# Performance work log

Hardware: AMD Instinct MI355X
Metric: run time of the kernel (lower is better)

## Reference

```python
"""Hybrid streaming-encoder trunk layer (Hymba-style parallel head groups).

Each layer splits its mixing width (= D_MODEL) into two head groups that read the
same residual-stream input x (the post-normalised stream):
  group A: differential attention, 4 heads, block-causal chunk mask (CHUNK=64), rotary q/k
  group B: gMLP spatial gating, 4 channel groups, causal lower-triangular 128x128
           position mixing inside 128-position chunks
One combined input projection feeds both groups. The group outputs are concatenated
and passed through one output projection. DeepNorm post-LayerNorm follows, then a gated
MLP with a causal depthwise width-3 convolution on the gate branch, then DeepNorm
post-LayerNorm again.

Inputs: x (BATCH, SEQ, D_MODEL) float32 plus per-layer parameters stacked on a
leading DEPTH axis. Output: (BATCH, SEQ, D_MODEL).
"""
import math
import jax, jax.numpy as jnp
from jax import lax

D_MODEL = 1024
BATCH = 4
SEQ = 8192
DEPTH = 1

CHUNK = 64
Q_BLOCK = 128
ATT_WIDTH = D_MODEL // 2
N_DIFF_HEADS = 4
DIFF_HEAD_DIM = ATT_WIDTH // (2 * N_DIFF_HEADS)
GMLP_WIDTH = D_MODEL - ATT_WIDTH
N_GMLP_GROUPS = 4
GMLP_GROUP_DIM = GMLP_WIDTH // N_GMLP_GROUPS
GMLP_CHUNK = 128
IN_WIDTH = 3 * ATT_WIDTH + 2 * GMLP_WIDTH
D_FF = 2816
CONV_WIDTH = 3
ROPE_THETA = 10000.0
LN_EPS = 1e-5
DEEPNORM_ALPHA = (2 * DEPTH) ** 0.25
DEEPNORM_BETA = (8 * DEPTH) ** -0.25


def layer_norm(x, g, b):
    xf = x.astype(jnp.float32)
    mu = jnp.mean(xf, axis=-1, keepdims=True)
    var = jnp.mean(jnp.square(xf - mu), axis=-1, keepdims=True)
    y = (xf - mu) * lax.rsqrt(var + LN_EPS) * g.astype(jnp.float32) + b.astype(jnp.float32)
    return y.astype(x.dtype)


def rms_norm(x, g):
    xf = x.astype(jnp.float32)
    y = xf * lax.rsqrt(jnp.mean(jnp.square(xf), axis=-1, keepdims=True) + LN_EPS) * g.astype(jnp.float32)
    return y.astype(x.dtype)


def rope_tables(seq_len):
    pos = jnp.arange(seq_len, dtype=jnp.float32)
    inv_freq = 1.0 / (ROPE_THETA ** (jnp.arange(0, DIFF_HEAD_DIM, 2, dtype=jnp.float32) / DIFF_HEAD_DIM))
    ang = pos[:, None] * inv_freq[None, :]
    ang = jnp.concatenate([ang, ang], axis=-1)
    return jnp.cos(ang), jnp.sin(ang)


def apply_rope(t, cos, sin):
    half = DIFF_HEAD_DIM // 2
    t1, t2 = t[..., :half], t[..., half:]
    rot = jnp.concatenate([-t2, t1], axis=-1)
    out = t.astype(jnp.float32) * cos[None, :, None, :] + rot.astype(jnp.float32) * sin[None, :, None, :]
    return out.astype(t.dtype)


def diff_attention(q, k, v, lam, cos, sin):
    """q, k: (B, S, 2H, dh); v: (B, S, H, 2dh) -> (B, S, H, 2dh). Block-causal chunk mask."""
    B, S = q.shape[0], q.shape[1]
    n_blk = S // Q_BLOCK
    q = apply_rope(q, cos, sin) * (DIFF_HEAD_DIM ** -0.5)
    k = apply_rope(k, cos, sin)
    q_blocks = q.reshape(B, n_blk, Q_BLOCK, 2 * N_DIFF_HEADS, DIFF_HEAD_DIM).transpose(1, 0, 3, 2, 4)
    kt = k.transpose(0, 2, 1, 3)
    vt = v.transpose(0, 2, 1, 3)
    k_chunk = jnp.arange(S, dtype=jnp.int32) // CHUNK
    q_chunk = k_chunk.reshape(n_blk, Q_BLOCK)

    def one_block(args):
        q_blk, qc = args
        s = jnp.einsum('bhqd,bhkd->bhqk', q_blk, kt, preferred_element_type=jnp.float32)
        mask = k_chunk[None, :] <= qc[:, None]
        p = jax.nn.softmax(jnp.where(mask, s, -jnp.inf), axis=-1)
        p = p.reshape(B, N_DIFF_HEADS, 2, Q_BLOCK, S)
        a = (p[:, :, 0] - lam * p[:, :, 1]).astype(vt.dtype)
        return jnp.einsum('bhqk,bhkd->bhqd', a, vt)

    o = lax.map(one_block, (q_blocks, q_chunk))
    return o.transpose(1, 0, 3, 2, 4).reshape(B, S, N_DIFF_HEADS, 2 * DIFF_HEAD_DIM)


def spatial_gating(z, ln_g, ln_b, w_s, b_s):
    """gMLP spatial gating. z: (B, S, 2*GMLP_WIDTH) after GELU -> (B, S, GMLP_WIDTH)."""
    B, S = z.shape[0], z.shape[1]
    n_c = S // GMLP_CHUNK
    u, vg = z[..., :GMLP_WIDTH], z[..., GMLP_WIDTH:]
    vg = vg.reshape(B, S, N_GMLP_GROUPS, GMLP_GROUP_DIM)
    vg = layer_norm(vg, ln_g.reshape(N_GMLP_GROUPS, GMLP_GROUP_DIM), ln_b.reshape(N_GMLP_GROUPS, GMLP_GROUP_DIM))
    vg = vg.reshape(B, n_c, GMLP_CHUNK, N_GMLP_GROUPS, GMLP_GROUP_DIM)
    w_causal = jnp.tril(w_s)
    gate = jnp.einsum('gts,bcsgd->bctgd', w_causal, vg) + b_s.T[None, None, :, :, None]
    u = u.reshape(B, n_c, GMLP_CHUNK, N_GMLP_GROUPS, GMLP_GROUP_DIM)
    return (u * gate).reshape(B, S, GMLP_WIDTH)


def causal_dwconv(h, w, b):
    S = h.shape[1]
    hp = jnp.pad(h, ((0, 0), (CONV_WIDTH - 1, 0), (0, 0)))
    y = b
    for j in range(CONV_WIDTH):
        y = y + w[j] * hp[:, j:j + S]
    return y


def setup_inputs(seed: int = 0) -> dict:
    key = jax.random.key(seed)
    ks = jax.random.split(key, 24)
    f32 = jnp.float32
    nrm = lambda k, shape, scale: jax.random.normal(k, shape, f32) * scale
    L = DEPTH
    return {
        "x": jax.random.normal(ks[0], (BATCH, SEQ, D_MODEL), f32),
        "w_in": nrm(ks[1], (L, D_MODEL, IN_WIDTH), D_MODEL ** -0.5),
        "lambda_q1": nrm(ks[2], (L, DIFF_HEAD_DIM), 0.1),
        "lambda_k1": nrm(ks[3], (L, DIFF_HEAD_DIM), 0.1),
        "lambda_q2": nrm(ks[4], (L, DIFF_HEAD_DIM), 0.1),
        "lambda_k2": nrm(ks[5], (L, DIFF_HEAD_DIM), 0.1),
        "subln_g": 1.0 + nrm(ks[6], (L, 2 * DIFF_HEAD_DIM), 0.02),
        "gmlp_ln_g": 1.0 + nrm(ks[7], (L, GMLP_WIDTH), 0.02),
        "gmlp_ln_b": nrm(ks[8], (L, GMLP_WIDTH), 0.02),
        "w_spatial": nrm(ks[9], (L, N_GMLP_GROUPS, GMLP_CHUNK, GMLP_CHUNK), GMLP_CHUNK ** -0.5),
        "b_spatial": 1.0 + nrm(ks[10], (L, N_GMLP_GROUPS, GMLP_CHUNK), 0.02),
        "w_out": nrm(ks[11], (L, D_MODEL, D_MODEL), D_MODEL ** -0.5 * DEEPNORM_BETA),
        "ln1_g": 1.0 + nrm(ks[12], (L, D_MODEL), 0.02),
        "ln1_b": nrm(ks[13], (L, D_MODEL), 0.02),
        "w_gate": nrm(ks[14], (L, D_MODEL, D_FF), D_MODEL ** -0.5),
        "w_up": nrm(ks[15], (L, D_MODEL, D_FF), D_MODEL ** -0.5),
        "conv_w": nrm(ks[16], (L, CONV_WIDTH, D_FF), CONV_WIDTH ** -0.5),
        "conv_b": nrm(ks[17], (L, D_FF), 0.02),
        "w_down": nrm(ks[18], (L, D_FF, D_MODEL), D_FF ** -0.5 * DEEPNORM_BETA),
        "ln2_g": 1.0 + nrm(ks[19], (L, D_MODEL), 0.02),
        "ln2_b": nrm(ks[20], (L, D_MODEL), 0.02),
    }


def reference(x, w_in, lambda_q1, lambda_k1, lambda_q2, lambda_k2, subln_g, gmlp_ln_g, gmlp_ln_b,
              w_spatial, b_spatial, w_out, ln1_g, ln1_b, w_gate, w_up, conv_w, conv_b, w_down,
              ln2_g, ln2_b):
    B, S, _ = x.shape
    cos, sin = rope_tables(S)
    for l in range(DEPTH):
        lambda_init = 0.8 - 0.6 * math.exp(-0.3 * l)
        h = jnp.einsum('bsd,de->bse', x, w_in[l])
        qa = h[..., :ATT_WIDTH].reshape(B, S, 2 * N_DIFF_HEADS, DIFF_HEAD_DIM)
        ka = h[..., ATT_WIDTH:2 * ATT_WIDTH].reshape(B, S, 2 * N_DIFF_HEADS, DIFF_HEAD_DIM)
        va = h[..., 2 * ATT_WIDTH:3 * ATT_WIDTH].reshape(B, S, N_DIFF_HEADS, 2 * DIFF_HEAD_DIM)
        zb = h[..., 3 * ATT_WIDTH:]

        lam = (jnp.exp(jnp.sum(lambda_q1[l].astype(jnp.float32) * lambda_k1[l].astype(jnp.float32)))
               - jnp.exp(jnp.sum(lambda_q2[l].astype(jnp.float32) * lambda_k2[l].astype(jnp.float32)))
               + lambda_init)
        oa = diff_attention(qa, ka, va, lam, cos, sin)
        oa = (rms_norm(oa, subln_g[l]) * (1.0 - lambda_init)).reshape(B, S, ATT_WIDTH)

        ob = spatial_gating(jax.nn.gelu(zb, approximate=False), gmlp_ln_g[l], gmlp_ln_b[l],
                            w_spatial[l], b_spatial[l])

        mix = jnp.einsum('bse,ed->bsd', jnp.concatenate([oa, ob], axis=-1), w_out[l])
        x = layer_norm(DEEPNORM_ALPHA * x + mix, ln1_g[l], ln1_b[l])

        g = jnp.einsum('bsd,df->bsf', x, w_gate[l])
        up = jnp.einsum('bsd,df->bsf', x, w_up[l])
        g = causal_dwconv(g, conv_w[l], conv_b[l])
        f = jnp.einsum('bsf,fd->bsd', jax.nn.silu(g) * up, w_down[l])
        x = layer_norm(DEEPNORM_ALPHA * x + f, ln2_g[l], ln2_b[l])
    return x
```

## Files before the change

kernel.hip:

```cpp
#include <hip/hip_runtime.h>
#include <hip/hip_cooperative_groups.h>
#include <cstdio>
#include <cstdint>
namespace cg = cooperative_groups;
namespace pg8 {
#define PG8_LAS __attribute__((address_space(3)))
typedef unsigned short bf16_t;
typedef short bf16x8 __attribute__((ext_vector_type(8)));
typedef float f32x4 __attribute__((ext_vector_type(4)));
typedef unsigned u32x4 __attribute__((ext_vector_type(4)));
constexpr int BM = 256, BK = 64, HALF = 128, HTB = HALF * BK * 2  , STAGE_BYTES = 8 * HTB, NXCD = 8, WGM = 8;

__host__ __device__ __forceinline__ int lds_byte(int r, int c) { const int st = (r >> 4) * 2 + (c >> 5), rr = r & 15, cc = c & 31, ob = rr * 64 + cc * 2; return st * 1024 + (ob ^ (((ob >> 9) & 1) << 5)); }
__host__ __device__ __forceinline__ void stage_rc(int b, int& R, int& C) { const int st = b / 1024, sb = b % 1024, swz = sb ^ (((sb >> 9) & 1) << 5); R = (st >> 1) * 16 + swz / 64; C = (st & 1) * 32 + (swz % 64) / 2; }
__host__ __device__ __forceinline__ int perm32(int rho) { const int n = rho >> 4, i = rho & 15; return 8 * (i >> 2) + 4 * n + (i & 3); }

struct Unit { int pm, pn; };
struct Gemm { const bf16_t* A; const bf16_t* Bt; int M, N, K; };

struct StaticOrder {
    int nM, nN, nwg, G, c;
    __host__ __device__ void init(int M, int N, int G_, int c_) { nM = M / BM; nN = N / BM; nwg = nM * nN; G = G_; c = c_; }
    __host__ __device__ bool next(int i, Unit& u) const {
        const long L = (long)i * G + c; if (L >= nwg) return false;
// ... 9 lines not shown
typedef float f32x2 __attribute__((ext_vector_type(2)));
__device__ __forceinline__ f32x2 gelu_pk(f32x2 v) {
    const f32x2 av = __builtin_elementwise_abs(v), d = av * 0.2316418882f + 1.0f;
    f32x2 t; t.x = __builtin_amdgcn_rcpf(d.x); t.y = __builtin_amdgcn_rcpf(d.y);
    f32x2 q = t * 0.5307027145f + (-0.7265760135f); q = q * t + 0.7107068705f; q = q * t + (-0.142248368f); q = q * t + 0.127414796f; q = q * t;
    const f32x2 s = (v * v) * (-0.72134752044f);
    f32x2 e; e.x = __builtin_amdgcn_exp2f(s.x); e.y = __builtin_amdgcn_exp2f(s.y);
    const f32x2 m = v * (q * e), r = v - m;
    f32x2 o; o.x = v.x < 0.f ? m.x : r.x; o.y = v.y < 0.f ? m.y : r.y; return o;
}
template <class Epi, class Sched, bool ALIGN_EPI = false, bool SP2 = false>
__device__ __forceinline__ void gemm_phase(PG8_LAS unsigned char* lds, const Gemm g, const Sched& S, const Epi& E) {
    const int tid = threadIdx.x, wid = __builtin_amdgcn_readfirstlane(tid >> 6), lane = tid & 63, wr = wid >> 2, wc = wid & 3, fr = lane & 15, fq = lane >> 4;
    const int K = g.K, nt = K / BK;
    unsigned voffA[2], voffB[2];
#pragma unroll
    for (int i = 0; i < 2; ++i) { int R, C; stage_rc(tid * 16 + i * 8192, R, C); const int Rb = Epi::PERM ? ((R & ~31) + perm32(R & 31)) : R;
        voffA[i] = (unsigned)(R * K + C) * 2u; voffB[i] = (unsigned)(Rb * K + C) * 2u; }
    const size_t kstep = (size_t)(BK * 2);
    const size_t hstep = (size_t)HALF * K * 2;
    const size_t tstep = 2 * hstep;
    const unsigned ldsw = (unsigned)wid * 1024u;
    const int aoff = lds_byte(wr * 64 + fr, fq * 8), boff = lds_byte(wc * 32 + fr, fq * 8);
#define PG8_SA(b, h) (((b) * 2 + (h)) * HTB)
#define PG8_SB(b, h) ((4 + (b) * 2 + (h)) * HTB)
#define PG8_STAGE(bufoff, gbase, voff) do { _Pragma("unroll") for (int _i = 0; _i < 2; ++_i) \
        __builtin_amdgcn_global_load_lds((const unsigned*)((const char*)(gbase) + (voff)[_i]), (PG8_LAS unsigned*)(lds + (bufoff) + ldsw + _i * 8192), 16, 0, 0); } while (0)
#define PG8_LDA(dst, b, h) do { _Pragma("unroll") for (int m = 0; m < 4; ++m) _Pragma("unroll") for (int k = 0; k < 2; ++k) dst[m][k] = *(const PG8_LAS bf16x8*)(lds + PG8_SA(b, h) + aoff + m * 2048 + k * 1024); } while (0)
#define PG8_LDB(dst, b, h) do { _Pragma("unroll") for (int n = 0; n < 2; ++n) _Pragma("unroll") for (int k = 0; k < 2; ++k) dst[n][k] = *(const PG8_LAS bf16x8*)(lds + PG8_SB(b, h) + boff + n * 2048 + k * 1024); } while (0)
#define PG8_MMA(ai, bj, At, Bt) do { __builtin_amdgcn_s_setprio(1); _Pragma("unroll") for (int m = 0; m < 4; ++m) _Pragma("unroll") for (int n = 0; n < 2; ++n) _Pragma("unroll") for (int k = 0; k < 2; ++k) \
        acc[ai][bj][m][n] = __builtin_amdgcn_mfma_f32_16x16x32_bf16(Bt[n][k], At[m][k], acc[ai][bj][m][n], 0, 0, 0); __builtin_amdgcn_s_setprio(0); } while (0)
#define PG8_WAIT_V(n) asm volatile("s_waitcnt vmcnt(" #n ")" ::: "memory")
#define PG8_WAIT_L(n) asm volatile("s_waitcnt lgkmcnt(" #n ")" ::: "memory")
#define PG8_BAR __builtin_amdgcn_s_barrier()
#define PG8_SCHED __builtin_amdgcn_sched_barrier(0)
    Unit cur, nxt; int ui = 0;
    if (!S.next(0, cur)) return;
    f32x4 acc[2][2][4][2];
#pragma unroll
    for (int a = 0; a < 2; ++a)
#pragma unroll
        for (int b = 0; b < 2; ++b)
#pragma unroll
            for (int m = 0; m < 4; ++m)
#pragma unroll
                for (int n = 0; n < 2; ++n) acc[a][b][m][n] = (f32x4){0.f, 0.f, 0.f, 0.f};
    bf16x8 At[4][2], B0[2][2], B1[2][2];
    const char* cA = (const char*)g.A + (size_t)cur.pm * tstep; const char* cB = (const char*)g.Bt + (size_t)cur.pn * tstep;
    S.a_ready(cur);
    if constexpr (SP2) {
        PG8_STAGE(PG8_SB(0, 0), cB, voffB); PG8_STAGE(PG8_SB(0, 1), cB + hstep, voffB); PG8_STAGE(PG8_SA(0, 0), cA, voffA); PG8_STAGE(PG8_SA(0, 1), cA + hstep, voffA);
        if (wr == 1) PG8_BAR;
        PG8_WAIT_V(2); PG8_BAR;
        PG8_STAGE(PG8_SB(1, 0), cB + kstep, voffB); PG8_STAGE(PG8_SA(1, 0), cA + kstep, voffA); PG8_STAGE(PG8_SB(1, 1), cB + hstep + kstep, voffB);
        PG8_WAIT_V(6); PG8_BAR;
    } else {
        PG8_STAGE(PG8_SB(0, 0), cB, voffB); PG8_STAGE(PG8_SA(0, 0), cA, voffA); PG8_STAGE(PG8_SB(0, 1), cB + hstep, voffB); PG8_STAGE(PG8_SA(0, 1), cA + hstep, voffA);
        if (wr == 1) PG8_BAR;
        PG8_WAIT_V(4); PG8_BAR;
        PG8_STAGE(PG8_SB(1, 0), cB + kstep, voffB); PG8_STAGE(PG8_SA(1, 0), cA + kstep, voffA); PG8_STAGE(PG8_SB(1, 1), cB + hstep + kstep, voffB);
        PG8_WAIT_V(6); PG8_BAR;
    }
    for (;;) {
        const bool has_next = S.next(ui + 1, nxt);
        const char* nA = has_next ? (const char*)g.A + (size_t)nxt.pm * tstep : cA; const char* nB = has_next ? (const char*)g.Bt + (size_t)nxt.pn * tstep : cB;
        for (int t = 0; t < nt; t += 2) {
            const bool last = (t == nt - 2);
            const char* a1 = cA + (size_t)(t + 1) * kstep;
            const char* a2 = last ? nA : cA + (size_t)(t + 2) * kstep; const char* b2 = last ? nB : cB + (size_t)(t + 2) * kstep;
            const char* a3 = a2 + kstep; const char* b3 = b2 + kstep;
            if (last && has_next) S.a_ready(nxt);
            if constexpr (SP2) {
            PG8_LDB(B0, 0, 0); PG8_LDB(B1, 0, 1); PG8_SCHED; PG8_LDA(At, 0, 0); PG8_STAGE(PG8_SA(1, 1), a1 + hstep, voffA);
            PG8_WAIT_V(8); PG8_WAIT_L(0); PG8_BAR; PG8_MMA(0, 0, At, B0); PG8_MMA(0, 1, At, B1); PG8_BAR; PG8_SCHED;
            PG8_LDA(At, 0, 1); PG8_STAGE(PG8_SB(0, 0), b2, voffB); PG8_STAGE(PG8_SB(0, 1), b2 + hstep, voffB); PG8_STAGE(PG8_SA(0, 0), a2, voffA);
            PG8_WAIT_V(8); PG8_WAIT_L(0); PG8_BAR; PG8_MMA(1, 0, At, B0); PG8_MMA(1, 1, At, B1); PG8_BAR; PG8_SCHED;
            PG8_LDB(B0, 1, 0); PG8_LDB(B1, 1, 1); PG8_SCHED; PG8_LDA(At, 1, 0); PG8_STAGE(PG8_SA(0, 1), a2 + hstep, voffA);
            PG8_WAIT_V(8); PG8_WAIT_L(0); PG8_BAR; PG8_MMA(0, 0, At, B0); PG8_MMA(0, 1, At, B1); PG8_BAR; PG8_SCHED;
            PG8_LDA(At, 1, 1); PG8_STAGE(PG8_SB(1, 0), b3, voffB); PG8_STAGE(PG8_SB(1, 1), b3 + hstep, voffB); PG8_STAGE(PG8_SA(1, 0), a3, voffA);
            PG8_WAIT_V(8); PG8_WAIT_L(0); PG8_BAR; PG8_MMA(1, 0, At, B0); PG8_MMA(1, 1, At, B1); PG8_BAR; PG8_SCHED;
            } else {
            PG8_LDB(B0, 0, 0); PG8_SCHED; PG8_LDA(At, 0, 0); PG8_STAGE(PG8_SA(1, 1), a1 + hstep, voffA);
            PG8_WAIT_L(8); PG8_BAR; PG8_WAIT_L(0); PG8_MMA(0, 0, At, B0); PG8_BAR; PG8_SCHED;
            PG8_LDB(B1, 0, 1); PG8_STAGE(PG8_SB(0, 0), b2, voffB);
            PG8_BAR; PG8_WAIT_L(0); PG8_MMA(0, 1, At, B1); PG8_BAR;
            PG8_LDA(At, 0, 1); PG8_STAGE(PG8_SA(0, 0), a2, voffA);
            PG8_BAR; PG8_WAIT_L(0); PG8_MMA(1, 0, At, B0); PG8_BAR; PG8_SCHED;
            PG8_STAGE(PG8_SB(0, 1), b2 + hstep, voffB);
            PG8_WAIT_V(6); PG8_BAR; PG8_MMA(1, 1, At, B1); PG8_BAR;
            PG8_LDB(B0, 1, 0); PG8_SCHED; PG8_LDA(At, 1, 0); PG8_STAGE(PG8_SA(0, 1), a2 + hstep, voffA);
            PG8_WAIT_L(8); PG8_BAR; PG8_WAIT_L(0); PG8_MMA(0, 0, At, B0); PG8_BAR; PG8_SCHED;
            PG8_LDB(B1, 1, 1); PG8_STAGE(PG8_SB(1, 0), b3, voffB);
            PG8_BAR; PG8_WAIT_L(0); PG8_MMA(0, 1, At, B1); PG8_BAR;
            PG8_LDA(At, 1, 1); PG8_STAGE(PG8_SA(1, 0), a3, voffA);
            PG8_BAR; PG8_WAIT_L(0); PG8_MMA(1, 0, At, B0); PG8_BAR; PG8_SCHED;
            PG8_STAGE(PG8_SB(1, 1), b3 + hstep, voffB);
            PG8_WAIT_V(6); PG8_BAR; PG8_MMA(1, 1, At, B1); PG8_BAR;
            }
        }
        if constexpr (ALIGN_EPI) { if (wr == 0) PG8_BAR; }
        if constexpr (!Epi::AFTER_DRAIN) { E(acc, cur, wr, wc, fr, fq); S.done(cur); }
        if (!has_next) break;
#pragma unroll
        for (int a = 0; a < 2; ++a)
#pragma unroll
            for (int b = 0; b < 2; ++b)
#pragma unroll
                for (int m = 0; m < 4; ++m)
#pragma unroll
                    for (int n = 0; n < 2; ++n) acc[a][b][m][n] = (f32x4){0.f, 0.f, 0.f, 0.f};
        cur = nxt; cA = nA; cB = nB; ++ui;
        if constexpr (ALIGN_EPI) { if (wr == 1) PG8_BAR; }
    }
    PG8_WAIT_V(0);
    if constexpr (!ALIGN_EPI) { if (wr == 0) PG8_BAR; }
    PG8_BAR;
    if constexpr (Epi::AFTER_DRAIN) { E.fused(acc, cur, wr, wc, fr, fq, lds, wid, lane); S.done(cur); }
#undef PG8_SA
#undef PG8_SB
#undef PG8_STAGE
#undef PG8_LDA
#undef PG8_LDB
#undef PG8_MMA
#undef PG8_WAIT_V
#undef PG8_WAIT_L
#undef PG8_BAR
#undef PG8_SCHED
}
}

#ifndef MK_N_LAUNCHES
#define MK_N_LAUNCHES 1
#endif
constexpr int BATCH = 4, SEQ = 8192, DM = 1024, M = BATCH * SEQ, NIN = 2560, FF = 2816, NGU = 2 * FF, QKVP = 1536;
constexpr float LN_EPS = 1e-5f;
constexpr float ALPHA = 1.189207115002721f;
constexpr float C2 = 0.125f * 1.4426950408889634f;
constexpr int NPHASE = 9;
constexpr size_t MiB = 1u << 20;
constexpr size_t WS_WIN = 1 * MiB, WS_WO = 6 * MiB, WS_WGU = 8 * MiB, WS_WD = 19 * MiB, WS_ROPE = 25 * MiB, WS_TRIL = 27 * MiB, WS_X1B = 28 * MiB;
constexpr size_t WS_BIG = 92 * MiB;
constexpr size_t WS_XB = WS_BIG, WS_QKV = WS_BIG + 64 * MiB, WS_Z = WS_BIG + 160 * MiB, WS_CAT = WS_BIG + 224 * MiB;
constexpr size_t WS_G = WS_BIG, WS_U = WS_BIG + 176 * MiB, WS_END = WS_BIG + 352 * MiB;
constexpr int LDS_BYTES = 147456;

#define LAS __attribute__((address_space(3)))
typedef unsigned short bf16_t;
typedef short bf16x8 __attribute__((ext_vector_type(8)));
typedef short s16x4 __attribute__((ext_vector_type(4)));
typedef float f32x4 __attribute__((ext_vector_type(4)));
typedef float f32x2 __attribute__((ext_vector_type(2)));
typedef unsigned u32x4 __attribute__((ext_vector_type(4)));
typedef unsigned u32x2 __attribute__((ext_vector_type(2)));
using pg8::cvt_pk_bf16;
using pg8::Unit;

__device__ __forceinline__ float wave_sum(float v) {
#pragma unroll
    for (int o = 1; o < 64; o <<= 1) v += __shfl_xor(v, o);
    return v;
}
__device__ __forceinline__ float bf2f(unsigned short h) { return __uint_as_float((unsigned)h << 16); }
__device__ __forceinline__ float bflo(unsigned w) { return __uint_as_float(w << 16); }
__device__ __forceinline__ float bfhi(unsigned w) { return __uint_as_float(w & 0xffff0000u); }

struct EpiIn {
    static constexpr bool PERM = true, AFTER_DRAIN = false;
    bf16_t* QKV; bf16_t* Z; const float* rope;
    __device__ __forceinline__ void operator()(const f32x4 (&acc)[2][2][4][2], const Unit& u, int wr, int wc, int fr, int fq) const {
        const int row0 = u.pm * 256 + wr * 64 + fr, colt = u.pn * 256;
#pragma unroll
        for (int ai = 0; ai < 2; ++ai)
#pragma unroll
            for (int m = 0; m < 4; ++m) {
                const int row = row0 + ai * 128 + m * 16;
#pragma unroll
                for (int bj = 0; bj < 2; ++bj) {
                    const int c0 = colt + bj * 128 + wc * 32 + 8 * fq;
                    f32x4 v0 = acc[ai][bj][m][0], v1 = acc[ai][bj][m][1];
                    if (colt < 1024) {
                        const int d = (c0 & 63) >> 1, pos = row & (SEQ - 1);
                        const f32x4 cs = *(const f32x4*)(rope + pos * 64 + d), sn = *(const f32x4*)(rope + pos * 64 + 32 + d);
                        f32x4 lo = v0 * cs - v1 * sn, hi = v1 * cs + v0 * sn;
                        if (colt < 512) { lo = lo * C2; hi = hi * C2; }
                        bf16_t* p = QKV + (size_t)row * QKVP + (c0 & ~63) + d;
                        u32x2 a, b; a.x = cvt_pk_bf16(lo[0], lo[1]); a.y = cvt_pk_bf16(lo[2], lo[3]); b.x = cvt_pk_bf16(hi[0], hi[1]); b.y = cvt_pk_bf16(hi[2], hi[3]);
                        *(u32x2*)p = a; *(u32x2*)(p + 32) = b;
                    } else if (colt < 1536) {
                        u32x4 w; w.x = cvt_pk_bf16(v0[0], v0[1]); w.y = cvt_pk_bf16(v0[2], v0[3]); w.z = cvt_pk_bf16(v1[0], v1[1]); w.w = cvt_pk_bf16(v1[2], v1[3]);
                        *(u32x4*)(QKV + (size_t)row * QKVP + c0) = w;
                    } else {
                        const pg8::f32x2 a = pg8::gelu_pk((pg8::f32x2){v0[0], v0[1]}), b = pg8::gelu_pk((pg8::f32x2){v0[2], v0[3]}), c = pg8::gelu_pk((pg8::f32x2){v1[0], v1[1]}), e = pg8::gelu_pk((pg8::f32x2){v1[2], v1[3]});
                        u32x4 w; w.x = cvt_pk_bf16(a.x, a.y); w.y = cvt_pk_bf16(b.x, b.y); w.z = cvt_pk_bf16(c.x, c.y); w.w = cvt_pk_bf16(e.x, e.y);
                        *(u32x4*)(Z + (size_t)row * 1024 + (c0 - 1536)) = w;
                    }
                }
            }
    }
};
struct EpiRes {
    static constexpr bool PERM = false, AFTER_DRAIN = false;
    const float* base; float* out;
    __device__ __forceinline__ void operator()(const f32x4 (&acc)[2][2][4][2], const Unit& u, int wr, int wc, int fr, int fq) const {
        const int row0 = u.pm * 256 + wr * 64 + fr, col0 = u.pn * 256 + wc * 32 + 4 * fq;
#pragma unroll
        for (int ai = 0; ai < 2; ++ai)
#pragma unroll
            for (int m = 0; m < 4; ++m) {
                const size_t off = (size_t)(row0 + ai * 128 + m * 16) * DM + col0;
#pragma unroll
                for (int bj = 0; bj < 2; ++bj)
#pragma unroll
                    for (int n = 0; n < 2; ++n) { const f32x4 bs = *(const f32x4*)(base + off + bj * 128 + n * 16); *(f32x4*)(out + off + bj * 128 + n * 16) = bs * ALPHA + acc[ai][bj][m][n]; }
            }
    }
};
struct EpiGU {
    static constexpr bool PERM = true, AFTER_DRAIN = false;
    bf16_t* G; bf16_t* U;
    __device__ __forceinline__ void operator()(const f32x4 (&acc)[2][2][4][2], const Unit& u, int wr, int wc, int fr, int fq) const {
        const int row0 = u.pm * 256 + wr * 64 + fr, f0 = u.pn * 128 + wc * 32 + 8 * fq;
#pragma unroll
        for (int ai = 0; ai < 2; ++ai)
#pragma unroll
            for (int m = 0; m < 4; ++m) {
                const size_t off = (size_t)(row0 + ai * 128 + m * 16) * FF + f0;
#pragma unroll
                for (int bj = 0; bj < 2; ++bj) {
                    const f32x4 v0 = acc[ai][bj][m][0], v1 = acc[ai][bj][m][1];
                    u32x4 w; w.x = cvt_pk_bf16(v0[0], v0[1]); w.y = cvt_pk_bf16(v0[2], v0[3]); w.z = cvt_pk_bf16(v1[0], v1[1]); w.w = cvt_pk_bf16(v1[2], v1[3]);
                    *(u32x4*)((bj ? U : G) + off) = w;
                }
            }
    }
};

__device__ __forceinline__ unsigned f2bf(float f) { unsigned u = __builtin_bit_cast(unsigned, f); return (u + 0x7fffu + ((u >> 16) & 1u)) >> 16; }
__device__ __forceinline__ unsigned pk2(float lo, float hi) { return f2bf(lo) | (f2bf(hi) << 16); }
template <int MODE> __device__ __forceinline__ const float* wsrc(const float* W, const float* W2, int j, int& N) {
    if (MODE == 1) { if (j < 1024) { const int jj = j & 63; j = (j - jj) + 32 * ((jj >> 2) & 1) + 4 * (jj >> 3) + (jj & 3); } return W + j; }
    if (MODE == 2) { const int pn = j >> 8, bj = (j >> 7) & 1, f = (pn << 7) + (j & 127); return (bj ? W2 : W) + f; }
    return W + j;
}
template <int MODE> __device__ __forceinline__ void transpose_item(const float* W, const float* W2, int K, int N, int NOUT, bf16_t* WT, LAS float* scr, int item, int lane) {
    const int nblk = NOUT / 32, kb = item / nblk, nb = item % nblk, k0 = 64 * kb, n0 = 32 * nb;
    int Nn = N; const float* src = wsrc<MODE>(W, W2, n0 + (lane & 31), Nn);
#pragma unroll 8
    for (int i = 0; i < 32; ++i) { const int kk = 2 * i + (lane >> 5); scr[kk * 33 + (lane & 31)] = src[(size_t)(k0 + kk) * N]; }
    asm volatile("s_waitcnt lgkmcnt(0)" ::: "memory");
    const int c = lane & 7;
#pragma unroll
    for (int j = 0; j < 4; ++j) { const int n = (lane >> 3) + 8 * j; const LAS float* s = scr + (8 * c) * 33 + n;
        u32x4 o; o.x = pk2(s[0 * 33], s[1 * 33]); o.y = pk2(s[2 * 33], s[3 * 33]); o.z = pk2(s[4 * 33], s[5 * 33]); o.w = pk2(s[6 * 33], s[7 * 33]);
        *(u32x4*)(WT + (size_t)(n0 + n) * K + k0 + 8 * c) = o; }
    asm volatile("s_waitcnt lgkmcnt(0)" ::: "memory");
}
__device__ __forceinline__ void ln_row(const float* in, float* outf, bf16_t* outb, const float* g, const float* b, int lane) {
    const f32x4* xr = (const f32x4*)in + lane;
    f32x4 v[4]; float s = 0.f;
#pragma unroll
    for (int j = 0; j < 4; ++j) { v[j] = xr[64 * j]; s += (v[j].x + v[j].y) + (v[j].z + v[j].w); }
    const float mean = wave_sum(s) * (1.f / DM); float s2 = 0.f;
#pragma unroll
    for (int j = 0; j < 4; ++j) { v[j] = v[j] - mean; s2 += (v[j].x * v[j].x + v[j].y * v[j].y) + (v[j].z * v[j].z + v[j].w * v[j].w); }
    const float rstd = 1.f / sqrtf(wave_sum(s2) * (1.f / DM) + LN_EPS);
#pragma unroll
    for (int j = 0; j < 4; ++j) {
        const f32x4 gv = ((const f32x4*)g)[lane + 64 * j], bv = ((const f32x4*)b)[lane + 64 * j];
        const f32x4 y = v[j] * rstd * gv + bv;
        if (outf) ((f32x4*)outf)[lane + 64 * j] = y;
        if (outb) { u32x2 w; w.x = cvt_pk_bf16(y.x, y.y); w.y = cvt_pk_bf16(y.z, y.w); ((u32x2*)outb)[lane + 64 * j] = w; }
    }
}

namespace att {
constexpr int KB = 8192, VSTR = 288, VB = 64 * VSTR, BUF = 2 * KB + VB;
__device__ __forceinline__ s16x4 vtr(const LAS unsigned char* p) { return __builtin_bit_cast(s16x4, __builtin_amdgcn_ds_read_tr16_b64_v4i16((LAS s16x4*)p)); }

__device__ __forceinline__ void softmax_tile(f32x4 (&s)[4], float& m, float& l, f32x4 (&O)[8], bf16x8 (&P)[2]) {
    float mx = fmaxf(fmaxf(s[0][0], s[0][1]), fmaxf(s[0][2], s[0][3]));
#pragma unroll
    for (int T = 1; T < 4; ++T) mx = fmaxf(mx, fmaxf(fmaxf(s[T][0], s[T][1]), fmaxf(s[T][2], s[T][3])));
    mx = fmaxf(mx, __shfl_xor(mx, 16)); mx = fmaxf(mx, __shfl_xor(mx, 32));
    const float mn = fmaxf(m, mx);
    if (__any(mn > m)) {
        const float a = __builtin_amdgcn_exp2f(m - mn); l *= a;
#pragma unroll
        for (int t = 0; t < 8; ++t) O[t] = O[t] * a;
        m = mn;
    }
    float sum = 0.f; unsigned w[8];
#pragma unroll
    for (int T = 0; T < 4; ++T) {
        const float p0 = __builtin_amdgcn_exp2f(s[T][0] - m), p1 = __builtin_amdgcn_exp2f(s[T][1] - m), p2 = __builtin_amdgcn_exp2f(s[T][2] - m), p3 = __builtin_amdgcn_exp2f(s[T][3] - m);
        sum += (p0 + p1) + (p2 + p3); w[2 * T] = cvt_pk_bf16(p0, p1); w[2 * T + 1] = cvt_pk_bf16(p2, p3);
    }
    l += sum;
    P[0] = __builtin_bit_cast(bf16x8, (u32x4){w[0], w[1], w[2], w[3]});
    P[1] = __builtin_bit_cast(bf16x8, (u32x4){w[4], w[5], w[6], w[7]});
}

__device__ __forceinline__ void unit(LAS unsigned char* lds, const bf16_t* QKV, bf16_t* CAT, const float* subg, float lam, int b, int h, int u) {
    const int tid = threadIdx.x, lane = tid & 63, wid = __builtin_amdgcn_readfirstlane(tid >> 6), l15 = lane & 15, quad = lane >> 4;
    const size_t rowbase = (size_t)b * SEQ;
    const int q0 = 128 * u + 16 * wid, mychunk = q0 >> 6, NT = 2 * u + 2;
    const bf16_t* qp = QKV + (rowbase + q0 + l15) * QKVP + (2 * h) * 64 + 8 * quad;
    bf16x8 q1[2], q2[2];
    q1[0] = *(const bf16x8*)(qp); q1[1] = *(const bf16x8*)(qp + 32); q2[0] = *(const bf16x8*)(qp + 64); q2[1] = *(const bf16x8*)(qp + 96);
    const int skey = tid >> 3, spart = tid & 7, vkey = tid >> 4, vpart = tid & 15;
    const bf16_t* kg = QKV + (rowbase + skey) * QKVP + 512 + (2 * h) * 64 + spart * 8;
    const bf16_t* vg = QKV + (rowbase + vkey) * QKVP + 1024 + h * 128 + vpart * 8;
    const unsigned kl = skey * 128 + 16 * (spart ^ (skey & 7)), vl = 2 * KB + vkey * VSTR + vpart * 16;
    u32x4 rk1, rk2, rv0, rv1;
#define ATT_GLOAD(j) do { const size_t o_ = (size_t)(j) * 64 * QKVP; rk1 = *(const u32x4*)(kg + o_); rk2 = *(const u32x4*)(kg + o_ + 64); rv0 = *(const u32x4*)(vg + o_); rv1 = *(const u32x4*)(vg + o_ + 32 * QKVP); } while (0)
#define ATT_LSTORE(bufi) do { LAS unsigned char* B_ = lds + (bufi) * BUF; *(LAS u32x4*)(B_ + kl) = rk1; *(LAS u32x4*)(B_ + KB + kl) = rk2; *(LAS u32x4*)(B_ + vl) = rv0; *(LAS u32x4*)(B_ + vl + 32 * VSTR) = rv1; } while (0)
    f32x4 O1[8], O2[8];
#pragma unroll
    for (int t = 0; t < 8; ++t) { O1[t] = (f32x4){0.f, 0.f, 0.f, 0.f}; O2[t] = (f32x4){0.f, 0.f, 0.f, 0.f}; }
    float m1 = -INFINITY, m2 = -INFINITY, l1 = 0.f, l2 = 0.f;
    const unsigned koff0 = l15 * 128 + 16 * (quad ^ (l15 & 7)), koff1 = l15 * 128 + 16 * ((4 + quad) ^ (l15 & 7));
    const unsigned voff = 2 * KB + (4 * quad + (l15 >> 2)) * VSTR + (l15 & 3) * 8;
    ATT_GLOAD(0); ATT_LSTORE(0); __syncthreads();
    for (int j = 0; j < NT; ++j) {
        if (j + 1 < NT) ATT_GLOAD(j + 1);
        if (j <= mychunk) {
            const LAS unsigned char* B = lds + (j & 1) * BUF;
            f32x4 s1[4], s2[4];
#pragma unroll
            for (int T = 0; T < 4; ++T) {
                const bf16x8 a0 = *(const LAS bf16x8*)(B + T * 2048 + koff0), a1 = *(const LAS bf16x8*)(B + T * 2048 + koff1);
                const bf16x8 c0 = *(const LAS bf16x8*)(B + KB + T * 2048 + koff0), c1 = *(const LAS bf16x8*)(B + KB + T * 2048 + koff1);
                f32x4 z = (f32x4){0.f, 0.f, 0.f, 0.f};
                s1[T] = __builtin_amdgcn_mfma_f32_16x16x32_bf16(a0, q1[0], z, 0, 0, 0); s1[T] = __builtin_amdgcn_mfma_f32_16x16x32_bf16(a1, q1[1], s1[T], 0, 0, 0);
                s2[T] = __builtin_amdgcn_mfma_f32_16x16x32_bf16(c0, q2[0], z, 0, 0, 0); s2[T] = __builtin_amdgcn_mfma_f32_16x16x32_bf16(c1, q2[1], s2[T], 0, 0, 0);
            }
            bf16x8 P1[2], P2[2];
            softmax_tile(s1, m1, l1, O1, P1);
            softmax_tile(s2, m2, l2, O2, P2);
#pragma unroll
            for (int Td = 0; Td < 8; ++Td)
#pragma unroll
                for (int ks = 0; ks < 2; ++ks) {
                    const s16x4 lo = vtr(B + voff + (32 * ks) * VSTR + 32 * Td), hi = vtr(B + voff + (32 * ks + 16) * VSTR + 32 * Td);
                    const bf16x8 vf = (bf16x8){lo[0], lo[1], lo[2], lo[3], hi[0], hi[1], hi[2], hi[3]};
                    O1[Td] = __builtin_amdgcn_mfma_f32_16x16x32_bf16(vf, P1[ks], O1[Td], 0, 0, 0);
                    O2[Td] = __builtin_amdgcn_mfma_f32_16x16x32_bf16(vf, P2[ks], O2[Td], 0, 0, 0);
                }
        }
        if (j + 1 < NT) ATT_LSTORE((j + 1) & 1);
        __syncthreads();
    }
#undef ATT_GLOAD
#undef ATT_LSTORE
    l1 += __shfl_xor(l1, 16); l1 += __shfl_xor(l1, 32); l2 += __shfl_xor(l2, 16); l2 += __shfl_xor(l2, 32);
    const float r1 = 1.f / l1, r2 = lam / l2; float ss = 0.f;
#pragma unroll
    for (int t = 0; t < 8; ++t) { O1[t] = O1[t] * r1 - O2[t] * r2; ss += (O1[t][0] * O1[t][0] + O1[t][1] * O1[t][1]) + (O1[t][2] * O1[t][2] + O1[t][3] * O1[t][3]); }
    ss += __shfl_xor(ss, 16); ss += __shfl_xor(ss, 32);
    const float rn = 0.8f / sqrtf(ss * (1.f / 128.f) + LN_EPS);
    bf16_t* op = CAT + (rowbase + q0 + l15) * DM + h * 128 + 4 * quad;
#pragma unroll
    for (int t = 0; t < 8; ++t) { const f32x4 gv = *(const f32x4*)(subg + 16 * t + 4 * quad); const f32x4 y = O1[t] * rn * gv;
        u32x2 w; w.x = cvt_pk_bf16(y[0], y[1]); w.y = cvt_pk_bf16(y[2], y[3]); *(u32x2*)(op + 16 * t) = w; }
}
}

namespace gm {
constexpr int VSTR = 288;
__device__ __forceinline__ void unit(LAS unsigned char* lds, const bf16_t* Z, bf16_t* CAT, const bf16_t* TRIL, const float* lng, const float* lnb, const float* bs, int b, int c, int g) {
    const int tid = threadIdx.x, lane = tid & 63, wid = __builtin_amdgcn_readfirstlane(tid >> 6), l15 = lane & 15, quad = lane >> 4;
    const size_t row0 = (size_t)b * SEQ + 128 * c;
    {
        const int s = tid >> 2, seg = tid & 3;
        const bf16_t* zp = Z + (row0 + s) * 1024 + 512 + 128 * g + 32 * seg;
        float v[32];
#pragma unroll
        for (int i = 0; i < 4; ++i) { const u32x4 w = *(const u32x4*)(zp + 8 * i);
            v[8 * i + 0] = bflo(w.x); v[8 * i + 1] = bfhi(w.x); v[8 * i + 2] = bflo(w.y); v[8 * i + 3] = bfhi(w.y); v[8 * i + 4] = bflo(w.z); v[8 * i + 5] = bfhi(w.z); v[8 * i + 6] = bflo(w.w); v[8 * i + 7] = bfhi(w.w); }
        float sm = 0.f;
#pragma unroll
        for (int i = 0; i < 32; ++i) sm += v[i];
        sm += __shfl_xor(sm, 1); sm += __shfl_xor(sm, 2);
        const float mean = sm * (1.f / 128.f); float q = 0.f;
#pragma unroll
        for (int i = 0; i < 32; ++i) { v[i] -= mean; q += v[i] * v[i]; }
        q += __shfl_xor(q, 1); q += __shfl_xor(q, 2);
        const float rstd = 1.f / sqrtf(q * (1.f / 128.f) + LN_EPS);
        const float* gp = lng + 128 * g + 32 * seg; const float* bp = lnb + 128 * g + 32 * seg;
#pragma unroll
        for (int i = 0; i < 4; ++i) {
            const f32x4 g0 = *(const f32x4*)(gp + 8 * i), g1 = *(const f32x4*)(gp + 8 * i + 4), b0 = *(const f32x4*)(bp + 8 * i), b1 = *(const f32x4*)(bp + 8 * i + 4);
            u32x4 w;
            w.x = cvt_pk_bf16(v[8 * i + 0] * rstd * g0[0] + b0[0], v[8 * i + 1] * rstd * g0[1] + b0[1]);
            w.y = cvt_pk_bf16(v[8 * i + 2] * rstd * g0[2] + b0[2], v[8 * i + 3] * rstd * g0[3] + b0[3]);
            w.z = cvt_pk_bf16(v[8 * i + 4] * rstd * g1[0] + b1[0], v[8 * i + 5] * rstd * g1[1] + b1[1]);
            w.w = cvt_pk_bf16(v[8 * i + 6] * rstd * g1[2] + b1[2], v[8 * i + 7] * rstd * g1[3] + b1[3]);
            *(LAS u32x4*)(lds + s * VSTR + (32 * seg + 8 * i) * 2) = w;
        }
    }
    __syncthreads();
    const int t = 16 * wid + l15;
    f32x4 acc[8];
#pragma unroll
    for (int i = 0; i < 8; ++i) acc[i] = (f32x4){0.f, 0.f, 0.f, 0.f};
    const bf16_t* wp = TRIL + ((size_t)(g * 128 + t)) * 128 + 8 * quad;
    const unsigned voff = (8 * quad + (l15 >> 2)) * VSTR + (l15 & 3) * 8;
#pragma unroll
    for (int ks = 0; ks < 4; ++ks) {
        if (32 * ks <= 16 * wid + 15) {
            const bf16x8 wf = *(const bf16x8*)(wp + 32 * ks);
#pragma unroll
            for (int Td = 0; Td < 8; ++Td) {
                const s16x4 lo = att::vtr(lds + voff + (32 * ks) * VSTR + 32 * Td), hi = att::vtr(lds + voff + (32 * ks + 4) * VSTR + 32 * Td);
                const bf16x8 vf = (bf16x8){lo[0], lo[1], lo[2], lo[3], hi[0], hi[1], hi[2], hi[3]};
                acc[Td] = __builtin_amdgcn_mfma_f32_16x16x32_bf16(vf, wf, acc[Td], 0, 0, 0);
            }
        }
    }
    const float bt = bs[g * 128 + t];
    const bf16_t* up = Z + (row0 + t) * 1024 + 128 * g + 4 * quad;
    bf16_t* op = CAT + (row0 + t) * DM + 512 + 128 * g + 4 * quad;
#pragma unroll
    for (int Td = 0; Td < 8; ++Td) {
        const u32x2 uw = *(const u32x2*)(up + 16 * Td);
        u32x2 w; w.x = cvt_pk_bf16(bflo(uw.x) * (acc[Td][0] + bt), bfhi(uw.x) * (acc[Td][1] + bt)); w.y = cvt_pk_bf16(bflo(uw.y) * (acc[Td][2] + bt), bfhi(uw.y) * (acc[Td][3] + bt));
        *(u32x2*)(op + 16 * Td) = w;
    }
    __syncthreads();
}
}

#define RLX_AGENT __ATOMIC_RELAXED, __HIP_MEMORY_SCOPE_AGENT
#define XB_TMO      128
#define XB_XCNT(j)  (256  + 64 * (j))
#define XB_XSUB(j)  (1280 + 64 * (j))
#define XB_XGEN(j)  (2304 + 64 * (j))
#define XB_TOP      3328
#define XB_TOPGEN   3392
#define XCD_BAR_WORDS 3456
#define XB_SPIN_CAP (1u << 18)

__device__ __forceinline__ unsigned xb_ld(unsigned* p)              { return __hip_atomic_load(p, __ATOMIC_RELAXED, __HIP_MEMORY_SCOPE_AGENT); }
__device__ __forceinline__ unsigned xb_add(unsigned* p, unsigned v) { return __hip_atomic_fetch_add(p, v, __ATOMIC_RELAXED, __HIP_MEMORY_SCOPE_AGENT); }
__device__ __forceinline__ unsigned xb_xcc_id() { return (unsigned)__builtin_amdgcn_s_getreg((3 << 11) | 20) & 0xFu; }
#define XB_SPIN(cond, bar) do { unsigned _sp = 0; while (cond) { __builtin_amdgcn_s_sleep(1); \
    if ((++_sp & 255u) == 0u) { if (xb_ld(&(bar)[XB_TMO])) break; if (_sp > XB_SPIN_CAP) { atomicAdd(&(bar)[XB_TMO], 1u); break; } } } } while (0)

struct XcdBarrier {
    unsigned* bar; unsigned x;
    volatile LAS unsigned* st;
};

__device__ __forceinline__ XcdBarrier xcd_barrier_post(unsigned* bar, volatile LAS unsigned* st) {
    XcdBarrier b; b.bar = bar; b.x = xb_xcc_id(); b.st = st;
    if (threadIdx.x == 0) (void)xb_add(&bar[XB_XCNT(b.x)], 1u);
    return b;
}
__device__ __forceinline__ void xcd_barrier_complete(unsigned* bar, unsigned x, unsigned& nloc, unsigned& nx) {
    const unsigned G = gridDim.x * gridDim.y * gridDim.z;
    unsigned sum, cnt, mine, sp = 0u;
    for (;;) {
        sum = 0u; cnt = 0u; mine = 0u;
#pragma unroll
        for (unsigned j = 0; j < 16; ++j) { const unsigned c = xb_ld(&bar[XB_XCNT(j)]); sum += c; cnt += (c > 0u) ? 1u : 0u; mine = (j == x) ? c : mine; }
        if (sum == G) break;
        __builtin_amdgcn_s_sleep(1);
        if ((++sp & 255u) == 0u) { if (xb_ld(&bar[XB_TMO])) break; if (sp > XB_SPIN_CAP) { atomicAdd(&bar[XB_TMO], 1u); break; } }
    }
    nloc = mine > 0u ? mine : 1u; nx = cnt > 0u ? cnt : 1u;
}

__device__ __forceinline__ void xcd_barrier(const XcdBarrier& b) {
    asm volatile("s_waitcnt vmcnt(0)" ::: "memory");
    __syncthreads();
    if (threadIdx.x == 0) {
        unsigned* bar = b.bar;
        __builtin_amdgcn_s_waitcnt(0);
        unsigned nloc = b.st[0], nx = b.st[1];
        if (nloc == 0u) { xcd_barrier_complete(bar, b.x, nloc, nx); b.st[0] = nloc; b.st[1] = nx; }
        const unsigned old = xb_add(&bar[XB_XSUB(b.x)], 1u);
        const unsigned gen = old / nloc;
        if (old + 1u == (gen + 1u) * nloc) {
            __builtin_amdgcn_fence(__ATOMIC_RELEASE, "agent");
            asm volatile("s_waitcnt vmcnt(0)" ::: "memory");
            const unsigned og = xb_add(&bar[XB_TOP], 1u);
            const unsigned tg = og / nx;
            if (og + 1u == (tg + 1u) * nx) xb_add(&bar[XB_TOPGEN], 1u);
            else XB_SPIN(xb_ld(&bar[XB_TOPGEN]) == tg, bar);
            __builtin_amdgcn_fence(__ATOMIC_ACQUIRE, "agent");
            xb_add(&bar[XB_XGEN(b.x)], 1u);
            asm volatile("s_waitcnt vmcnt(0)" ::: "memory");
        } else {
            XB_SPIN(xb_ld(&bar[XB_XGEN(b.x)]) == gen, bar);
            __builtin_amdgcn_fence(__ATOMIC_ACQUIRE, "agent");
            asm volatile("s_waitcnt vmcnt(0)" ::: "memory");
        }
    }
    __syncthreads();
}

struct Args { const float* in[21]; float* out; unsigned char* ws; int ph_lo, ph_hi; };
enum { I_X = 0, I_WIN, I_LQ1, I_LK1, I_LQ2, I_LK2, I_SUBG, I_GLNG, I_GLNB, I_WSP, I_BSP, I_WOUT, I_LN1G, I_LN1B, I_WGATE, I_WUP, I_CONVW, I_CONVB, I_WDOWN, I_LN2G, I_LN2B };

__global__ void __launch_bounds__(512, 2) fwd(Args a) {
    extern __shared__ __attribute__((aligned(16))) unsigned char lds_raw[];
    LAS unsigned char* lds = (LAS unsigned char*)lds_raw;
    cg::grid_group grid = cg::this_grid();
    const int tid = threadIdx.x, lane = tid & 63, wave = __builtin_amdgcn_readfirstlane(tid >> 6);
// ... 142 lines not shown
```

Baseline: 1.732 ms.

## Pipeline diff-attention with direct-to-LDS loads and lazy softmax rescaling

Reworks the differential-attention inner loop. K and V tiles now go straight from global memory to LDS via global_load_lds instead of through registers, and the QK product for the next tile is software-pipelined against the exp/PV work of the current tile. Softmax uses a running negative max folded into the MFMA accumulator init, rescales only when a score exceeds a threshold of 8, and computes row sums with an MFMA against a ones vector. It also swaps the bf16 pack helper for a compiler conversion. This adds register pressure and a more complex LDS layout, and the lazy threshold rescale changes numerics slightly.

Result: faster. 1.658 ms (-4.3%).

```diff
diff --git a/kernel.hip b/kernel.hip
--- a/kernel.hip
+++ b/kernel.hip
@@ -185,7 +185,8 @@
 typedef float f32x2 __attribute__((ext_vector_type(2)));
 typedef unsigned u32x4 __attribute__((ext_vector_type(4)));
 typedef unsigned u32x2 __attribute__((ext_vector_type(2)));
-using pg8::cvt_pk_bf16;
+typedef __bf16 bf16x2_t __attribute__((ext_vector_type(2)));
+__device__ __forceinline__ unsigned cvt_pk_bf16(float lo, float hi) { f32x2 v = {lo, hi}; bf16x2_t b = __builtin_convertvector(v, bf16x2_t); return __builtin_bit_cast(unsigned, b); }
 using pg8::Unit;
 
 __device__ __forceinline__ float wave_sum(float v) {
@@ -307,30 +308,23 @@
 }
 
 namespace att {
-constexpr int KB = 8192, VSTR = 288, VB = 64 * VSTR, BUF = 2 * KB + VB;
+constexpr int KB = 8192, VSTR = 288, VB = 64 * VSTR, KSTAGE = 2 * KB, VOFF = 2 * KSTAGE;
 __device__ __forceinline__ s16x4 vtr(const LAS unsigned char* p) { return __builtin_bit_cast(s16x4, __builtin_amdgcn_ds_read_tr16_b64_v4i16((LAS s16x4*)p)); }
-
-__device__ __forceinline__ void softmax_tile(f32x4 (&s)[4], float& m, float& l, f32x4 (&O)[8], bf16x8 (&P)[2]) {
-    float mx = fmaxf(fmaxf(s[0][0], s[0][1]), fmaxf(s[0][2], s[0][3]));
-#pragma unroll
-    for (int T = 1; T < 4; ++T) mx = fmaxf(mx, fmaxf(fmaxf(s[T][0], s[T][1]), fmaxf(s[T][2], s[T][3])));
-    mx = fmaxf(mx, __shfl_xor(mx, 16)); mx = fmaxf(mx, __shfl_xor(mx, 32));
-    const float mn = fmaxf(m, mx);
-    if (__any(mn > m)) {
-        const float a = __builtin_amdgcn_exp2f(m - mn); l *= a;
-#pragma unroll
-        for (int t = 0; t < 8; ++t) O[t] = O[t] * a;
-        m = mn;
-    }
-    float sum = 0.f; unsigned w[8];
-#pragma unroll
-    for (int T = 0; T < 4; ++T) {
-        const float p0 = __builtin_amdgcn_exp2f(s[T][0] - m), p1 = __builtin_amdgcn_exp2f(s[T][1] - m), p2 = __builtin_amdgcn_exp2f(s[T][2] - m), p3 = __builtin_amdgcn_exp2f(s[T][3] - m);
-        sum += (p0 + p1) + (p2 + p3); w[2 * T] = cvt_pk_bf16(p0, p1); w[2 * T + 1] = cvt_pk_bf16(p2, p3);
-    }
-    l += sum;
-    P[0] = __builtin_bit_cast(bf16x8, (u32x4){w[0], w[1], w[2], w[3]});
-    P[1] = __builtin_bit_cast(bf16x8, (u32x4){w[4], w[5], w[6], w[7]});
+#define ATT_MFMA __builtin_amdgcn_mfma_f32_16x16x32_bf16
+__device__ __forceinline__ float max16(const f32x4 (&s)[4]) {
+    float a = fmaxf(fmaxf(s[0][0], s[0][1]), fmaxf(s[0][2], s[0][3]));
+#pragma unroll
+    for (int T = 1; T < 4; ++T) a = fmaxf(fmaxf(a, s[T][0]), fmaxf(fmaxf(s[T][1], s[T][2]), s[T][3]));
+    return a;
+}
+__device__ __forceinline__ float rowmax16(const f32x4 (&s)[4]) { float a = max16(s); a = fmaxf(a, __shfl_xor(a, 16)); a = fmaxf(a, __shfl_xor(a, 32)); return a; }
+__device__ __forceinline__ void rescale(f32x4 (&s)[4], float& negm, f32x4 (&O)[8], f32x4& L) {
+    const float dl = fmaxf(rowmax16(s), 0.f), f = __builtin_amdgcn_exp2f(-dl);
+#pragma unroll
+    for (int T = 0; T < 4; ++T) s[T] = s[T] - dl;
+    negm = negm - dl; L = L * f;
+#pragma unroll
+    for (int t = 0; t < 8; ++t) O[t] = O[t] * f;
 }
 
 __device__ __forceinline__ void unit(LAS unsigned char* lds, const bf16_t* QKV, bf16_t* CAT, const float* subg, float lam, int b, int h, int u) {
@@ -340,53 +334,68 @@
     const bf16_t* qp = QKV + (rowbase + q0 + l15) * QKVP + (2 * h) * 64 + 8 * quad;
     bf16x8 q1[2], q2[2];
     q1[0] = *(const bf16x8*)(qp); q1[1] = *(const bf16x8*)(qp + 32); q2[0] = *(const bf16x8*)(qp + 64); q2[1] = *(const bf16x8*)(qp + 96);
-    const int skey = tid >> 3, spart = tid & 7, vkey = tid >> 4, vpart = tid & 15;
-    const bf16_t* kg = QKV + (rowbase + skey) * QKVP + 512 + (2 * h) * 64 + spart * 8;
-    const bf16_t* vg = QKV + (rowbase + vkey) * QKVP + 1024 + h * 128 + vpart * 8;
-    const unsigned kl = skey * 128 + 16 * (spart ^ (skey & 7)), vl = 2 * KB + vkey * VSTR + vpart * 16;
-    u32x4 rk1, rk2, rv0, rv1;
-#define ATT_GLOAD(j) do { const size_t o_ = (size_t)(j) * 64 * QKVP; rk1 = *(const u32x4*)(kg + o_); rk2 = *(const u32x4*)(kg + o_ + 64); rv0 = *(const u32x4*)(vg + o_); rv1 = *(const u32x4*)(vg + o_ + 32 * QKVP); } while (0)
-#define ATT_LSTORE(bufi) do { LAS unsigned char* B_ = lds + (bufi) * BUF; *(LAS u32x4*)(B_ + kl) = rk1; *(LAS u32x4*)(B_ + KB + kl) = rk2; *(LAS u32x4*)(B_ + vl) = rv0; *(LAS u32x4*)(B_ + vl + 32 * VSTR) = rv1; } while (0)
-    f32x4 O1[8], O2[8];
+    const int pkey = 8 * wid + (lane >> 3), pchunk = (lane & 7) ^ (pkey & 7);
+    const bf16_t* kg = QKV + (rowbase + pkey) * QKVP + 512 + (2 * h) * 64 + pchunk * 8;
+    const bf16_t* vg = QKV + rowbase * QKVP + 1024 + h * 128;
+    unsigned vsrc[3];
+#pragma unroll
+    for (int i = 0; i < 3; ++i) { const int c = 64 * (wid + 8 * i) + lane, row = c / 18, ch = c % 18; vsrc[i] = (unsigned)((row < 64 ? row : 0) * QKVP + (ch < 16 ? ch : 0) * 8); }
+#define ATT_DMAK(j) do { const bf16_t* g_ = kg + (size_t)(j) * 64 * QKVP; LAS unsigned char* d_ = lds + ((j) & 1) * KSTAGE + wid * 1024; \
+        __builtin_amdgcn_global_load_lds((const unsigned*)g_, (LAS unsigned*)d_, 16, 0, 0); __builtin_amdgcn_global_load_lds((const unsigned*)(g_ + 64), (LAS unsigned*)(d_ + KB), 16, 0, 0); } while (0)
+#define ATT_DMAV(j) do { const bf16_t* g_ = vg + (size_t)(j) * 64 * QKVP; LAS unsigned char* d_ = lds + VOFF + ((j) & 1) * VB + wid * 1024; \
+        __builtin_amdgcn_global_load_lds((const unsigned*)(g_ + vsrc[0]), (LAS unsigned*)d_, 16, 0, 0); __builtin_amdgcn_global_load_lds((const unsigned*)(g_ + vsrc[1]), (LAS unsigned*)(d_ + 8192), 16, 0, 0); \
+        if (wid < 2) __builtin_amdgcn_global_load_lds((const unsigned*)(g_ + vsrc[2]), (LAS unsigned*)(d_ + 16384), 16, 0, 0); } while (0)
+#define ATT_DRAIN() asm volatile("s_waitcnt vmcnt(0)" ::: "memory")
+    f32x4 O1[8], O2[8], L1 = (f32x4){0.f, 0.f, 0.f, 0.f}, L2 = L1; float nm1 = 0.f, nm2 = 0.f;
 #pragma unroll
     for (int t = 0; t < 8; ++t) { O1[t] = (f32x4){0.f, 0.f, 0.f, 0.f}; O2[t] = (f32x4){0.f, 0.f, 0.f, 0.f}; }
-    float m1 = -INFINITY, m2 = -INFINITY, l1 = 0.f, l2 = 0.f;
     const unsigned koff0 = l15 * 128 + 16 * (quad ^ (l15 & 7)), koff1 = l15 * 128 + 16 * ((4 + quad) ^ (l15 & 7));
-    const unsigned voff = 2 * KB + (4 * quad + (l15 >> 2)) * VSTR + (l15 & 3) * 8;
-    ATT_GLOAD(0); ATT_LSTORE(0); __syncthreads();
-    for (int j = 0; j < NT; ++j) {
-        if (j + 1 < NT) ATT_GLOAD(j + 1);
-        if (j <= mychunk) {
-            const LAS unsigned char* B = lds + (j & 1) * BUF;
-            f32x4 s1[4], s2[4];
-#pragma unroll
-            for (int T = 0; T < 4; ++T) {
-                const bf16x8 a0 = *(const LAS bf16x8*)(B + T * 2048 + koff0), a1 = *(const LAS bf16x8*)(B + T * 2048 + koff1);
-                const bf16x8 c0 = *(const LAS bf16x8*)(B + KB + T * 2048 + koff0), c1 = *(const LAS bf16x8*)(B + KB + T * 2048 + koff1);
-                f32x4 z = (f32x4){0.f, 0.f, 0.f, 0.f};
-                s1[T] = __builtin_amdgcn_mfma_f32_16x16x32_bf16(a0, q1[0], z, 0, 0, 0); s1[T] = __builtin_amdgcn_mfma_f32_16x16x32_bf16(a1, q1[1], s1[T], 0, 0, 0);
-                s2[T] = __builtin_amdgcn_mfma_f32_16x16x32_bf16(c0, q2[0], z, 0, 0, 0); s2[T] = __builtin_amdgcn_mfma_f32_16x16x32_bf16(c1, q2[1], s2[T], 0, 0, 0);
-            }
-            bf16x8 P1[2], P2[2];
-            softmax_tile(s1, m1, l1, O1, P1);
-            softmax_tile(s2, m2, l2, O2, P2);
-#pragma unroll
-            for (int Td = 0; Td < 8; ++Td)
-#pragma unroll
-                for (int ks = 0; ks < 2; ++ks) {
-                    const s16x4 lo = vtr(B + voff + (32 * ks) * VSTR + 32 * Td), hi = vtr(B + voff + (32 * ks + 16) * VSTR + 32 * Td);
-                    const bf16x8 vf = (bf16x8){lo[0], lo[1], lo[2], lo[3], hi[0], hi[1], hi[2], hi[3]};
-                    O1[Td] = __builtin_amdgcn_mfma_f32_16x16x32_bf16(vf, P1[ks], O1[Td], 0, 0, 0);
-                    O2[Td] = __builtin_amdgcn_mfma_f32_16x16x32_bf16(vf, P2[ks], O2[Td], 0, 0, 0);
-                }
-        }
-        if (j + 1 < NT) ATT_LSTORE((j + 1) & 1);
-        __syncthreads();
-    }
-#undef ATT_GLOAD
-#undef ATT_LSTORE
-    l1 += __shfl_xor(l1, 16); l1 += __shfl_xor(l1, 32); l2 += __shfl_xor(l2, 16); l2 += __shfl_xor(l2, 32);
-    const float r1 = 1.f / l1, r2 = lam / l2; float ss = 0.f;
+    const unsigned voff = VOFF + (4 * quad + (l15 >> 2)) * VSTR + (l15 & 3) * 8;
+    const bf16x8 ones = (bf16x8){(short)0x3F80, (short)0x3F80, (short)0x3F80, (short)0x3F80, (short)0x3F80, (short)0x3F80, (short)0x3F80, (short)0x3F80};
+    f32x4 SA1[4], SA2[4], SB1[4], SB2[4];
+#define ATT_QK(S1_, S2_, T, Bk) do { \
+        const bf16x8 a0_ = *(const LAS bf16x8*)((Bk) + (T) * 2048 + koff0), a1_ = *(const LAS bf16x8*)((Bk) + (T) * 2048 + koff1); \
+        const bf16x8 c0_ = *(const LAS bf16x8*)((Bk) + KB + (T) * 2048 + koff0), c1_ = *(const LAS bf16x8*)((Bk) + KB + (T) * 2048 + koff1); \
+        S1_[T] = ATT_MFMA(a0_, q1[0], ((f32x4){nm1, nm1, nm1, nm1}), 0, 0, 0); S2_[T] = ATT_MFMA(c0_, q2[0], ((f32x4){nm2, nm2, nm2, nm2}), 0, 0, 0); \
+        S1_[T] = ATT_MFMA(a1_, q1[1], S1_[T], 0, 0, 0); S2_[T] = ATT_MFMA(c1_, q2[1], S2_[T], 0, 0, 0); } while (0)
+    ATT_DMAK(0); ATT_DMAV(0); ATT_DMAK(1); ATT_DRAIN();
+    __syncthreads();
+#pragma unroll
+    for (int T = 0; T < 4; ++T) ATT_QK(SA1, SA2, T, lds);
+    { const float r1 = rowmax16(SA1), r2 = rowmax16(SA2);
+#pragma unroll
+      for (int T = 0; T < 4; ++T) { SA1[T] = SA1[T] - r1; SA2[T] = SA2[T] - r2; }
+      nm1 -= r1; nm2 -= r2; }
+    __syncthreads();
+#define ATT_STEP(C1, C2, N1, N2, j) do { \
+        if ((j) + 2 < NT) ATT_DMAK((j) + 2); \
+        if ((j) + 1 < NT) ATT_DMAV((j) + 1); \
+        if ((j) <= mychunk) { \
+            const LAS unsigned char* Bk_ = lds + (((j) + 1) & 1) * KSTAGE; const LAS unsigned char* Bv_ = lds + ((j) & 1) * VB; \
+            const bool nxt_ = ((j) + 1 <= mychunk); \
+            if (__any(fmaxf(max16(C1), max16(C2)) > 8.f)) { rescale(C1, nm1, O1, L1); rescale(C2, nm2, O2, L2); } \
+            unsigned w1_[8], w2_[8]; \
+            _Pragma("unroll") for (int T = 0; T < 4; ++T) { \
+                if (nxt_) ATT_QK(N1, N2, T, Bk_); \
+                w1_[2 * T] = cvt_pk_bf16(__builtin_amdgcn_exp2f(C1[T][0]), __builtin_amdgcn_exp2f(C1[T][1])); w1_[2 * T + 1] = cvt_pk_bf16(__builtin_amdgcn_exp2f(C1[T][2]), __builtin_amdgcn_exp2f(C1[T][3])); \
+                w2_[2 * T] = cvt_pk_bf16(__builtin_amdgcn_exp2f(C2[T][0]), __builtin_amdgcn_exp2f(C2[T][1])); w2_[2 * T + 1] = cvt_pk_bf16(__builtin_amdgcn_exp2f(C2[T][2]), __builtin_amdgcn_exp2f(C2[T][3])); } \
+            _Pragma("unroll") for (int ks = 0; ks < 2; ++ks) { \
+                const bf16x8 P1_ = __builtin_bit_cast(bf16x8, (u32x4){w1_[4 * ks], w1_[4 * ks + 1], w1_[4 * ks + 2], w1_[4 * ks + 3]}); \
+                const bf16x8 P2_ = __builtin_bit_cast(bf16x8, (u32x4){w2_[4 * ks], w2_[4 * ks + 1], w2_[4 * ks + 2], w2_[4 * ks + 3]}); \
+                L1 = ATT_MFMA(ones, P1_, L1, 0, 0, 0); L2 = ATT_MFMA(ones, P2_, L2, 0, 0, 0); \
+                _Pragma("unroll") for (int Td = 0; Td < 8; ++Td) { \
+                    const s16x4 lo_ = vtr(Bv_ + voff + (32 * ks) * VSTR + 32 * Td), hi_ = vtr(Bv_ + voff + (32 * ks + 16) * VSTR + 32 * Td); \
+                    const bf16x8 vf_ = (bf16x8){lo_[0], lo_[1], lo_[2], lo_[3], hi_[0], hi_[1], hi_[2], hi_[3]}; \
+                    O1[Td] = ATT_MFMA(vf_, P1_, O1[Td], 0, 0, 0); O2[Td] = ATT_MFMA(vf_, P2_, O2[Td], 0, 0, 0); } } \
+        } \
+        ATT_DRAIN(); __syncthreads(); } while (0)
+    for (int j = 0; j < NT; j += 2) { ATT_STEP(SA1, SA2, SB1, SB2, j); ATT_STEP(SB1, SB2, SA1, SA2, j + 1); }
+#undef ATT_STEP
+#undef ATT_QK
+#undef ATT_DMAK
+#undef ATT_DMAV
+#undef ATT_DRAIN
+    const float r1 = 1.f / L1[0], r2 = lam / L2[0]; float ss = 0.f;
 #pragma unroll
     for (int t = 0; t < 8; ++t) { O1[t] = O1[t] * r1 - O2[t] * r2; ss += (O1[t][0] * O1[t][0] + O1[t][1] * O1[t][1]) + (O1[t][2] * O1[t][2] + O1[t][3] * O1[t][3]); }
     ss += __shfl_xor(ss, 16); ss += __shfl_xor(ss, 32);
```
